# Kernel tuning notes

Hardware: AMD Instinct MI355X
Metric: run time of the kernel (lower is better)

The kernel has to match this reference:

```python
import math
import jax, jax.numpy as jnp
from jax import lax

D_MODEL = 1024
BATCH = 8
SEQ = 4096
DEPTH = 2
DEC_BATCH = 128
DEC_SEQ = 4
PAST_LEN = 16384

N_MIXERS = 2
HEAD_DIM = 64
A_HEADS = 12
A_KV_HEADS = 4
A_GROUP = A_HEADS // A_KV_HEADS
WINDOW = 128
BLOCK = 128
W_BUF = min(WINDOW, PAST_LEN)
B_WIDTH = 768
B_GROUPS = 4
B_GROUP_DIM = B_WIDTH // B_GROUPS
CHUNK = 128
X_HEADS = 4
X_WIDTH = X_HEADS * HEAD_DIM
N_MEM = 256
D_FF = 2816
CONV_W = 3
N_A = (DEPTH + 1) // 2
N_B = DEPTH // 2
A_Q = A_HEADS * HEAD_DIM
A_KV = A_KV_HEADS * HEAD_DIM
A_IN = A_Q + 2 * A_KV + X_WIDTH
A_OUT = A_Q + X_WIDTH
B_IN = 2 * B_WIDTH + X_WIDTH
B_OUT = B_WIDTH + X_WIDTH
EPS = 1e-6
NEG = -1e30


def rms_norm(x, g):
    xf = x.astype(jnp.float32)
    y = xf * lax.rsqrt(jnp.mean(xf * xf, axis=-1, keepdims=True) + EPS)
    return (y * g.astype(jnp.float32)).astype(x.dtype)


def alibi_slopes(n):
    def pow2(m):
        start = 2.0 ** (-8.0 / m)
        return [start ** (i + 1) for i in range(m)]
    p = 2 ** int(math.floor(math.log2(n)))
    s = pow2(p)
    if p < n:
        s = s + pow2(2 * p)[0::2][: n - p]
    return jnp.asarray(s, jnp.float32)


def sink_gqa_attention(q, k, v, dist, valid, slopes, sinks):
    *lead, nq, _, hd = q.shape
    qg = q.reshape(*lead, nq, A_KV_HEADS, A_GROUP, hd)
    s = jnp.einsum('...qhgd,...khd->...hgqk', qg, k).astype(jnp.float32) * (hd ** -0.5)
    s = s - slopes.reshape(A_KV_HEADS, A_GROUP, 1, 1) * dist[..., None, None, :, :]
    s = jnp.where(valid[..., None, None, :, :], s, NEG)
    sink = sinks.astype(jnp.float32).reshape(A_KV_HEADS, A_GROUP, 1, 1)
    m = jnp.maximum(jnp.max(s, axis=-1, keepdims=True), sink)
    e = jnp.exp(s - m)
    p = e / (jnp.sum(e, axis=-1, keepdims=True) + jnp.exp(sink - m))
    o = jnp.einsum('...hgqk,...khd->...qhgd', p.astype(v.dtype), v)
    return o.reshape(*lead, nq, A_HEADS * hd)


def swa_prompt(q, k, v, slopes, sinks):
    n, t = q.shape[:2]
    nb = t // BLOCK
    qb = q.reshape(n, nb, BLOCK, A_HEADS, HEAD_DIM)

    def band(x):
        xb = x.reshape(n, nb, BLOCK, A_KV_HEADS, HEAD_DIM)
        prev = jnp.pad(xb[:, :-1], ((0, 0), (1, 0), (0, 0), (0, 0), (0, 0)))
        return jnp.concatenate([prev, xb], axis=2)

    i = jnp.arange(BLOCK)[:, None]
    j = jnp.arange(2 * BLOCK)[None, :]
    d = i + BLOCK - j
    kpos = jnp.arange(nb)[:, None, None] * BLOCK - BLOCK + j[None]
    valid = (d >= 0) & (d < WINDOW) & (kpos >= 0)
    dist = jnp.broadcast_to(d.astype(jnp.float32), valid.shape)
    o = sink_gqa_attention(qb, band(k), band(v), dist[None], valid[None], slopes, sinks)
    return o.reshape(n, t, A_Q)


def swa_sample(q, k_new, v_new, k_buf, v_buf, slopes, sinks):
    s = q.shape[1]
    k = jnp.concatenate([k_buf, k_new], axis=1)
    v = jnp.concatenate([v_buf, v_new], axis=1)
    i = jnp.arange(s)[:, None]
    j = jnp.arange(W_BUF + s)[None, :]
    d = i + W_BUF - j
    valid = (d >= 0) & (d < WINDOW)
    o = sink_gqa_attention(q, k, v, d.astype(jnp.float32)[None], valid[None], slopes, sinks)
    return o, k[:, -W_BUF:], v[:, -W_BUF:]


def chunk_spatial_gate(u, vn, w_s, b_s):
    n, t, _ = vn.shape
    L = min(t, CHUNK)
    vc = vn.reshape(n, t // L, L, B_GROUPS, B_GROUP_DIM)
    w = jnp.tril(w_s[:, :L, :L])
    mixed = jnp.einsum('gij,ncjgd->ncigd', w, vc) + b_s[:, :L].T[None, None, :, :, None]
    return u * mixed.reshape(n, t, B_WIDTH)


def memory_kv(mem, g, w, kg):
    n, m, _ = mem.shape
    kv = rms_norm(mem, g) @ w
    mk, mv = jnp.split(kv, 2, axis=-1)
    mk = rms_norm(mk.reshape(n, m, X_HEADS, HEAD_DIM), kg)
    return mk, mv.reshape(n, m, X_HEADS, HEAD_DIM)


def memory_attention(q, mk, mv):
    n, t = q.shape[:2]
    s = jnp.einsum('nthd,nmhd->nhtm', q, mk).astype(jnp.float32) * (HEAD_DIM ** -0.5)
    p = jax.nn.softmax(s, axis=-1)
    o = jnp.einsum('nhtm,nmhd->nthd', p.astype(mv.dtype), mv)
    return o.reshape(n, t, X_WIDTH)


def conv_ffn(x, g, w_in, conv_w, conv_b, w_down, prefix):
    t = x.shape[1]
    gu = rms_norm(x, g) @ w_in
    a, up = jnp.split(gu, 2, axis=-1)
    full = jnp.concatenate([prefix, a], axis=1)
    c = conv_b + sum(conv_w[r] * full[:, r:r + t] for r in range(CONV_W))
    y = (jax.nn.silu(c) * up) @ w_down
    return y, full[:, -(CONV_W - 1):]


def run_group(x, p, is_prompt, mem=None, mem_k_in=None, mem_v_in=None,
              win_k_in=None, win_v_in=None, conv_in=None):
    n, t, _ = x.shape
    slopes = alibi_slopes(A_HEADS)
    win_k, win_v, chunk_v, mem_ks, mem_vs, convs = [], [], [], [], [], []
    for i in range(DEPTH):
        if is_prompt:
            mk, mv = memory_kv(mem, p['mem_norm_g'][i], p['w_mem_kv'][i], p['xk_norm'][i])
            mem_ks.append(mk)
            mem_vs.append(mv)
        else:
            mk, mv = mem_k_in[i], mem_v_in[i]
        h = rms_norm(x, p['norm1_g'][i])
        if i % N_MIXERS == 0:
            a = i // N_MIXERS
            z = h @ p['w_in_a'][a]
            q, k, v, xq = jnp.split(z, [A_Q, A_Q + A_KV, A_Q + 2 * A_KV], axis=-1)
            q = rms_norm(q.reshape(n, t, A_HEADS, HEAD_DIM), p['q_norm_a'][a])
            k = rms_norm(k.reshape(n, t, A_KV_HEADS, HEAD_DIM), p['k_norm_a'][a])
            v = v.reshape(n, t, A_KV_HEADS, HEAD_DIM)
            if is_prompt:
                o = swa_prompt(q, k, v, slopes, p['sinks_a'][a])
                nk, nv = k[:, t - W_BUF:], v[:, t - W_BUF:]
            else:
                o, nk, nv = swa_sample(q, k, v, win_k_in[a], win_v_in[a], slopes, p['sinks_a'][a])
            win_k.append(nk)
            win_v.append(nv)
            w_out = p['w_out_a'][a]
        else:
            b = i // N_MIXERS
            z = h @ p['w_in_b'][b]
            uv, xq = z[..., :2 * B_WIDTH], z[..., 2 * B_WIDTH:]
            u, v = jnp.split(jax.nn.gelu(uv, approximate=False), 2, axis=-1)
            vn = rms_norm(v, p['v_norm_b'][b])
            o = chunk_spatial_gate(u, vn, p['w_s_b'][b], p['b_s_b'][b])
            chunk_v.append(vn[:, ((t - 1) // CHUNK) * CHUNK:])
            w_out = p['w_out_b'][b]
        xq = rms_norm(xq.reshape(n, t, X_HEADS, HEAD_DIM), p['xq_norm'][i])
        xo = memory_attention(xq, mk, mv)
        x = x + jnp.concatenate([o, xo], axis=-1) @ w_out
        prefix = jnp.zeros((n, CONV_W - 1, D_FF), x.dtype) if is_prompt else conv_in[i]
        yf, cst = conv_ffn(x, p['norm2_g'][i], p['w_ffn_in'][i], p['conv_w'][i],
                           p['conv_b'][i], p['w_down'][i], prefix)
        convs.append(cst)
        x = x + yf
    return (x, jnp.stack(win_k), jnp.stack(win_v), jnp.stack(chunk_v),
            mem_ks, mem_vs, jnp.stack(convs))


def setup_inputs(seed: int = 0) -> dict:
    key = jax.random.key(seed)
    ks = jax.random.split(key, 32)
    f32 = jnp.float32
    res = (2 * DEPTH) ** -0.5

    def nrm(k, shape, scale):
        return jax.random.normal(k, shape, f32) * scale

    def gain(k, shape):
        return 1.0 + 0.02 * jax.random.normal(k, shape, f32)

    return {
        'x_prompt': nrm(ks[0], (BATCH, SEQ, D_MODEL), 1.0),
        'x_sample': nrm(ks[1], (DEC_BATCH, DEC_SEQ, D_MODEL), 1.0),
        'cache_win_k': nrm(ks[2], (N_A, DEC_BATCH, W_BUF, A_KV_HEADS, HEAD_DIM), 1.0),
        'cache_win_v': nrm(ks[3], (N_A, DEC_BATCH, W_BUF, A_KV_HEADS, HEAD_DIM), 1.0),
        'cache_mem_k': nrm(ks[4], (DEPTH, DEC_BATCH, N_MEM, X_HEADS, HEAD_DIM), 1.0),
        'cache_mem_v': nrm(ks[5], (DEPTH, DEC_BATCH, N_MEM, X_HEADS, HEAD_DIM), 1.0),
        'state_conv': nrm(ks[6], (DEPTH, DEC_BATCH, CONV_W - 1, D_FF), 1.0),
        'mem_prompt': nrm(ks[7], (BATCH, N_MEM, D_MODEL), 1.0),
        'norm1_g': gain(ks[8], (DEPTH, D_MODEL)),
        'norm2_g': gain(ks[9], (DEPTH, D_MODEL)),
        'mem_norm_g': gain(ks[10], (DEPTH, D_MODEL)),
        'w_in_a': nrm(ks[11], (N_A, D_MODEL, A_IN), D_MODEL ** -0.5),
        'q_norm_a': gain(ks[12], (N_A, HEAD_DIM)),
        'k_norm_a': gain(ks[13], (N_A, HEAD_DIM)),
        'sinks_a': nrm(ks[14], (N_A, A_HEADS), 0.5),
        'w_out_a': nrm(ks[15], (N_A, A_OUT, D_MODEL), A_OUT ** -0.5 * res),
        'w_in_b': nrm(ks[16], (N_B, D_MODEL, B_IN), D_MODEL ** -0.5),
        'v_norm_b': gain(ks[17], (N_B, B_WIDTH)),
        'w_s_b': nrm(ks[18], (N_B, B_GROUPS, CHUNK, CHUNK), CHUNK ** -0.5),
        'b_s_b': gain(ks[19], (N_B, B_GROUPS, CHUNK)),
        'w_out_b': nrm(ks[20], (N_B, B_OUT, D_MODEL), B_OUT ** -0.5 * res),
        'w_mem_kv': nrm(ks[21], (DEPTH, D_MODEL, 2 * X_WIDTH), D_MODEL ** -0.5),
        'xq_norm': gain(ks[22], (DEPTH, HEAD_DIM)),
        'xk_norm': gain(ks[23], (DEPTH, HEAD_DIM)),
        'w_ffn_in': nrm(ks[24], (DEPTH, D_MODEL, 2 * D_FF), D_MODEL ** -0.5),
        'conv_w': nrm(ks[25], (DEPTH, CONV_W, D_FF), CONV_W ** -0.5),
        'conv_b': nrm(ks[26], (DEPTH, D_FF), 0.02),
        'w_down': nrm(ks[27], (DEPTH, D_FF, D_MODEL), D_FF ** -0.5 * res),
    }


def reference(x_prompt, x_sample, cache_win_k, cache_win_v, cache_mem_k, cache_mem_v,
              state_conv, mem_prompt, norm1_g, norm2_g, mem_norm_g, w_in_a, q_norm_a,
              k_norm_a, sinks_a, w_out_a, w_in_b, v_norm_b, w_s_b, b_s_b, w_out_b,
              w_mem_kv, xq_norm, xk_norm, w_ffn_in, conv_w, conv_b, w_down):
    p = dict(norm1_g=norm1_g, norm2_g=norm2_g, mem_norm_g=mem_norm_g, w_in_a=w_in_a,
             q_norm_a=q_norm_a, k_norm_a=k_norm_a, sinks_a=sinks_a, w_out_a=w_out_a,
             w_in_b=w_in_b, v_norm_b=v_norm_b, w_s_b=w_s_b, b_s_b=b_s_b, w_out_b=w_out_b,
             w_mem_kv=w_mem_kv, xq_norm=xq_norm, xk_norm=xk_norm, w_ffn_in=w_ffn_in,
             conv_w=conv_w, conv_b=conv_b, w_down=w_down)
    (y_prompt, win_k_prompt, win_v_prompt, chunk_v_prompt, mem_ks, mem_vs,
     conv_prompt) = run_group(x_prompt, p, True, mem=mem_prompt)
    mem_k_prompt = jnp.stack(mem_ks)
    mem_v_prompt = jnp.stack(mem_vs)
    (y_sample, win_k_sample, win_v_sample, chunk_v_sample, _, _,
     conv_sample) = run_group(x_sample, p, False, mem_k_in=cache_mem_k, mem_v_in=cache_mem_v,
                              win_k_in=cache_win_k, win_v_in=cache_win_v, conv_in=state_conv)
    return (y_prompt, y_sample, win_k_prompt, win_v_prompt, chunk_v_prompt, mem_k_prompt,
            mem_v_prompt, conv_prompt, win_k_sample, win_v_sample, chunk_v_sample, conv_sample)
```

## Files before the change

### kernel.hip

```cpp
#include <hip/hip_runtime.h>
#include <hip/hip_cooperative_groups.h>
#include <cstdio>
#include <cstdint>
namespace cg = cooperative_groups;

#ifndef MK_N_LAUNCHES
#define MK_N_LAUNCHES 1
#endif

#ifndef DUP
#define DUP -1
#endif
#define LAS __attribute__((address_space(3)))
typedef unsigned short bf16_t;
typedef short bf16x8 __attribute__((ext_vector_type(8)));
typedef short s16x4 __attribute__((ext_vector_type(4)));
typedef float f32x4 __attribute__((ext_vector_type(4)));
typedef float f32x2 __attribute__((ext_vector_type(2)));
typedef float f32x16 __attribute__((ext_vector_type(16)));
typedef unsigned u32x4 __attribute__((ext_vector_type(4)));
typedef unsigned u32x2 __attribute__((ext_vector_type(2)));
typedef __bf16 bf16x2_t __attribute__((ext_vector_type(2)));

constexpr int DM = 1024, NBATCH = 8, SEQ = 4096, MP = NBATCH * SEQ, NDEC = 128, DSEQ = 4, MS = NDEC * DSEQ, M = MP + MS;
constexpr int NMEM = 256, MMEM = NBATCH * NMEM;
constexpr int DFF = 2816, NFF = 2 * DFF;
constexpr int NINA = 1536, NINB = 1792;
constexpr float EPS = 1e-6f;
constexpr float LOG2E = 1.4426950408889634f;
constexpr int NPHASE = 11;

constexpr size_t O_Y = 0, O_WKP = 34078720, O_WVP = 34340864, O_CVP = 34603008, O_MKP = 35389440, O_MVP = 36438016, O_CONVP = 37486592,
                 O_WKS = 37576704, O_WVS = 41771008, O_CVS = 45965312, O_CONVS = 46358528, O_END = 47800320;

constexpr size_t MiB = 1u << 20;
constexpr size_t WS_SSQ = 0, WS_GT = 1 * MiB;
constexpr size_t WS_WINA = 2 * MiB, WS_WOUTA = 5 * MiB, WS_WINB = 7 * MiB, WS_WOUTB = 11 * MiB, WS_WMKV = 13 * MiB, WS_WFFN = 15 * MiB,
                 WS_WDOWN = 37 * MiB, WS_WST = 48 * MiB;
constexpr size_t WS_MEMB = 50 * MiB, WS_MK = 54 * MiB, WS_MV = 56 * MiB;
constexpr size_t WS_XB = 58 * MiB;
constexpr size_t WS_H = 124 * MiB;
constexpr size_t WS_Q = WS_H, WS_K = WS_Q + (size_t)M * 768 * 2, WS_V = WS_K + (size_t)M * 256 * 2, WS_XQ = WS_V + (size_t)M * 256 * 2,
                 WS_O = WS_XQ + (size_t)M * 256 * 2, WS_U = WS_O + (size_t)M * 1024 * 2, WS_GV = WS_U + (size_t)M * 768 * 2;
constexpr size_t WS_SIDE = 384 * MiB, SIDE_N = (size_t)128 * 2 * DFF;
constexpr size_t WS_END = WS_SIDE + 3 * SIDE_N * 4;
static_assert(WS_GV + (size_t)M * 768 * 2 <= WS_SIDE && WS_H + (size_t)M * DFF * 2 <= WS_SIDE, "mixer buffers / hidden below the side buffers");
static_assert(WS_END <= 512 * MiB, "ws");

namespace pg8 {
constexpr int BM = 256, BK = 64, HALF = 128, HTB = HALF * BK * 2, STAGE_BYTES = 8 * HTB, NXCD = 8, WGM = 8;
__host__ __device__ __forceinline__ int lds_byte(int r, int c) { const int st = (r >> 4) * 2 + (c >> 5), rr = r & 15, cc = c & 31, ob = rr * 64 + cc * 2; return st * 1024 + (ob ^ (((ob >> 9) & 1) << 5)); }
__host__ __device__ __forceinline__ void stage_rc(int b, int& R, int& C) { const int st = b / 1024, sb = b % 1024, swz = sb ^ (((sb >> 9) & 1) << 5); R = (st >> 1) * 16 + swz / 64; C = (st & 1) * 32 + (swz % 64) / 2; }
__host__ __device__ __forceinline__ int perm32(int rho) { const int n = rho >> 4, i = rho & 15; return 8 * (i >> 2) + 4 * n + (i & 3); }

struct Unit { int pm, pn; };
struct Gemm { const bf16_t* A; const bf16_t* Bt; int lda, K; };

struct StaticOrder {
    int nM, nN, nwg, G, c;
    __device__ void init(int Mr, int N, int G_, int c_) { nM = Mr / BM; nN = N / BM; nwg = nM * nN; G = G_; c = c_; }
    __device__ bool next(int i, Unit& u) const {
        const long L = (long)i * G + c; if (L >= nwg) return false;
        int wgid = (int)L; { const int q = nwg / NXCD, r = nwg % NXCD, xcd = wgid % NXCD, off = wgid / NXCD; wgid = (xcd < r ? xcd * (q + 1) : r * (q + 1) + (xcd - r) * q) + off; }
        const int nig = WGM * nN, gid = wgid / nig, fm = gid * WGM, gsz = (nM - fm) < WGM ? (nM - fm) : WGM;
        u.pm = fm + ((wgid % nig) % gsz); u.pn = (wgid % nig) / gsz; return true;
    }
};

template <class Epi, bool ALIGN_EPI, bool SP2>
__device__ __forceinline__ void gemm_phase(LAS unsigned char* lds, const Gemm g, const StaticOrder& S, const Epi& E) {
    const int tid = threadIdx.x, wid = __builtin_amdgcn_readfirstlane(tid >> 6), lane = tid & 63, wr = wid >> 2, wc = wid & 3, fr = lane & 15, fq = lane >> 4;
    const int K = g.K, nt = K / BK, lda = g.lda;
    unsigned voffA[2], voffB[2];
#pragma unroll
    for (int i = 0; i < 2; ++i) { int R, C; stage_rc(tid * 16 + i * 8192, R, C); const int Rb = (R & ~31) + perm32(R & 31);
        voffA[i] = (unsigned)(R * lda + C) * 2u; voffB[i] = (unsigned)(Rb * K + C) * 2u; }
    const size_t kstep = (size_t)(BK * 2);
    const size_t hstepA = (size_t)HALF * lda * 2, hstepB = (size_t)HALF * K * 2;
    const size_t tstepA = 2 * hstepA, tstepB = 2 * hstepB;
    const unsigned ldsw = (unsigned)wid * 1024u;
    const int aoff = lds_byte(wr * 64 + fr, fq * 8), boff = lds_byte(wc * 32 + fr, fq * 8);
#define PG8_SA(b, h) (((b) * 2 + (h)) * HTB)
#define PG8_SB(b, h) ((4 + (b) * 2 + (h)) * HTB)
#define PG8_STAGE(bufoff, gbase, voff) do { _Pragma("unroll") for (int _i = 0; _i < 2; ++_i) \
        __builtin_amdgcn_global_load_lds((const unsigned*)((const char*)(gbase) + (voff)[_i]), (LAS unsigned*)(lds + (bufoff) + ldsw + _i * 8192), 16, 0, 0); } while (0)
#define PG8_LDA(dst, b, h) do { _Pragma("unroll") for (int m = 0; m < 4; ++m) _Pragma("unroll") for (int k = 0; k < 2; ++k) dst[m][k] = *(const LAS bf16x8*)(lds + PG8_SA(b, h) + aoff + m * 2048 + k * 1024); } while (0)
#define PG8_LDB(dst, b, h) do { _Pragma("unroll") for (int n = 0; n < 2; ++n) _Pragma("unroll") for (int k = 0; k < 2; ++k) dst[n][k] = *(const LAS bf16x8*)(lds + PG8_SB(b, h) + boff + n * 2048 + k * 1024); } while (0)
#define PG8_MMA(ai, bj, At, Bt) do { __builtin_amdgcn_s_setprio(1); _Pragma("unroll") for (int m = 0; m < 4; ++m) _Pragma("unroll") for (int n = 0; n < 2; ++n) _Pragma("unroll") for (int k = 0; k < 2; ++k) \
        acc[ai][bj][m][n] = __builtin_amdgcn_mfma_f32_16x16x32_bf16(Bt[n][k], At[m][k], acc[ai][bj][m][n], 0, 0, 0); __builtin_amdgcn_s_setprio(0); } while (0)
#define PG8_WAIT_V(n) asm volatile("s_waitcnt vmcnt(" #n ")" ::: "memory")
#define PG8_WAIT_L(n) asm volatile("s_waitcnt lgkmcnt(" #n ")" ::: "memory")
#define PG8_BAR __builtin_amdgcn_s_barrier()
#define PG8_SCHED __builtin_amdgcn_sched_barrier(0)
    Unit cur, nxt; int ui = 0;
    if (!S.next(0, cur)) return;
    f32x4 acc[2][2][4][2];
#pragma unroll
    for (int a = 0; a < 2; ++a)
#pragma unroll
        for (int b = 0; b < 2; ++b)
#pragma unroll
            for (int m = 0; m < 4; ++m)
#pragma unroll
                for (int n = 0; n < 2; ++n) acc[a][b][m][n] = (f32x4){0.f, 0.f, 0.f, 0.f};
    bf16x8 At[4][2], B0[2][2], B1[2][2];
    const char* cA = (const char*)g.A + (size_t)cur.pm * tstepA; const char* cB = (const char*)g.Bt + (size_t)cur.pn * tstepB;
    if constexpr (SP2) {
        PG8_STAGE(PG8_SB(0, 0), cB, voffB); PG8_STAGE(PG8_SB(0, 1), cB + hstepB, voffB); PG8_STAGE(PG8_SA(0, 0), cA, voffA); PG8_STAGE(PG8_SA(0, 1), cA + hstepA, voffA);
        if (wr == 1) PG8_BAR;
        PG8_WAIT_V(2); PG8_BAR;
        PG8_STAGE(PG8_SB(1, 0), cB + kstep, voffB); PG8_STAGE(PG8_SA(1, 0), cA + kstep, voffA); PG8_STAGE(PG8_SB(1, 1), cB + hstepB + kstep, voffB);
        PG8_WAIT_V(6); PG8_BAR;
    } else {
        PG8_STAGE(PG8_SB(0, 0), cB, voffB); PG8_STAGE(PG8_SA(0, 0), cA, voffA); PG8_STAGE(PG8_SB(0, 1), cB + hstepB, voffB); PG8_STAGE(PG8_SA(0, 1), cA + hstepA, voffA);
        if (wr == 1) PG8_BAR;
        PG8_WAIT_V(4); PG8_BAR;
        PG8_STAGE(PG8_SB(1, 0), cB + kstep, voffB); PG8_STAGE(PG8_SA(1, 0), cA + kstep, voffA); PG8_STAGE(PG8_SB(1, 1), cB + hstepB + kstep, voffB);
        PG8_WAIT_V(6); PG8_BAR;
    }
// ... 82 lines not shown
    const f32x2 s = (v * v) * (-0.72134752044f);
    f32x2 e; e.x = __builtin_amdgcn_exp2f(s.x); e.y = __builtin_amdgcn_exp2f(s.y);
    const f32x2 m = v * (q * e), r = v - m;
    f32x2 o; o.x = v.x < 0.f ? m.x : r.x; o.y = v.y < 0.f ? m.y : r.y; return o;
}
__device__ __forceinline__ f32x4 gelu4(f32x4 v) { const f32x2 a = gelu_pk((f32x2){v[0], v[1]}), b = gelu_pk((f32x2){v[2], v[3]}); return (f32x4){a.x, a.y, b.x, b.y}; }
__device__ __forceinline__ float dot4(f32x4 v) { return (v[0] * v[0] + v[1] * v[1]) + (v[2] * v[2] + v[3] * v[3]); }
__device__ __forceinline__ unsigned short f2bf_s(float f) { return (unsigned short)(cvtpk(f, 0.f) & 0xffffu); }
__device__ __forceinline__ float alibi_slope(int h) { return h < 8 ? exp2f(-(float)(h + 1)) : exp2f(-0.5f - (float)(h - 8)); }

struct Params {
    const float* in[28];
    float* out;
    unsigned char* ws;
    int ph_lo, ph_hi;
};

#define EPI_ARGS const f32x4 (&acc)[2][2][4][2], const Unit& u, int wr, int wc, int fr, int fq
#define FOR_AI_M _Pragma("unroll") for (int ai = 0; ai < 2; ++ai) _Pragma("unroll") for (int m = 0; m < 4; ++m)
#define BIG_ROWS(E) do { const int row0_ = u.pm * 256 + wr * 64 + fr; FOR_AI_M { f32x4 v_[2][2]; \
    _Pragma("unroll") for (int bj = 0; bj < 2; ++bj) _Pragma("unroll") for (int n = 0; n < 2; ++n) v_[bj][n] = acc[ai][bj][m][n]; \
    (E).row(v_, row0_ + ai * 128 + m * 16, u.pn, wc, fq); } } while (0)

__device__ __forceinline__ void head_norm(f32x4 (&v)[2][2], const float* gp, int fq) {
    float ss = (dot4(v[0][0]) + dot4(v[0][1])) + (dot4(v[1][0]) + dot4(v[1][1]));
    ss += __shfl_xor(ss, 16); ss += __shfl_xor(ss, 32);
    const float inv = rsqrtf(ss * (1.f / 64.f) + EPS);
#pragma unroll
    for (int bj = 0; bj < 2; ++bj)
#pragma unroll
        for (int n = 0; n < 2; ++n) { const f32x4 g = *(const f32x4*)(gp + 32 * bj + 8 * fq + 4 * n); v[bj][n] = v[bj][n] * inv * g; }
}

struct EpiInA {
    const float* ssq; bf16_t* Qb; const float* gt; float* out;
    __device__ __forceinline__ void row(f32x4 (&v)[2][2], int row, int pn, int wc, int fq) const {
        const int typ = pn < 3 ? 0 : pn - 2;
        const size_t doff = typ == 0 ? 0 : (size_t)M * 768 + (size_t)(typ - 1) * M * 256;
        const int ld = typ == 0 ? 768 : 256, cb = typ == 0 ? (pn * 4 + wc) * 64 : wc * 64;
        const float rs = rsqrtf(ssq[row] * (1.f / 1024.f) + EPS);
#pragma unroll
        for (int bj = 0; bj < 2; ++bj)
#pragma unroll
            for (int n = 0; n < 2; ++n) v[bj][n] = v[bj][n] * rs;
        if (typ != 2) head_norm(v, gt + typ * 64, fq);
#pragma unroll
        for (int bj = 0; bj < 2; ++bj) *(u32x4*)(Qb + doff + (size_t)row * ld + cb + 32 * bj + 8 * fq) = pack8(v[bj][0], v[bj][1]);
        if (typ == 1 || typ == 2) {
            long wo = -1;
            if (row >= MP) { const int ns = row - MP; wo = (long)O_WKS + (long)(typ - 1) * (long)(O_WVS - O_WKS) + (long)((ns >> 2) * 128 + 124 + (ns & 3)) * 256; }
            else if ((row & 4095) >= 3968) { const int b = row >> 12, t = row & 4095; wo = (long)O_WKP + (long)(typ - 1) * (long)(O_WVP - O_WKP) + (long)(b * 128 + t - 3968) * 256; }
            if (wo >= 0) { float* wout = out + wo;
#pragma unroll
                for (int bj = 0; bj < 2; ++bj)
#pragma unroll
                    for (int n = 0; n < 2; ++n) *(f32x4*)(wout + wc * 64 + 32 * bj + 8 * fq + 4 * n) = v[bj][n];
            }
        }
    }
    __device__ __forceinline__ void operator()(EPI_ARGS) const { BIG_ROWS(*this); }
};

struct EpiMemKV {
    const float* ssq; const float* xk; float *outk, *outv; bf16_t *MK, *MV;
    __device__ __forceinline__ void row(f32x4 (&v)[2][2], int row, int pn, int wc, int fq) const {
        const int layer = pn >> 1; const bool isv = pn & 1;
        float* of = (isv ? outv : outk) + (size_t)layer * MMEM * 256; bf16_t* ob = (isv ? MV : MK) + (size_t)layer * MMEM * 256;
        const float rs = rsqrtf(ssq[row] * (1.f / 1024.f) + EPS);
#pragma unroll
        for (int bj = 0; bj < 2; ++bj)
#pragma unroll
            for (int n = 0; n < 2; ++n) v[bj][n] = v[bj][n] * rs;
        if (!isv) head_norm(v, xk + layer * 64, fq);
#pragma unroll
        for (int bj = 0; bj < 2; ++bj) {
            const size_t o = (size_t)row * 256 + wc * 64 + 32 * bj + 8 * fq;
            *(u32x4*)(ob + o) = pack8(v[bj][0], v[bj][1]);
            *(f32x4*)(of + o) = v[bj][0]; *(f32x4*)(of + o + 4) = v[bj][1];
        }
    }
    __device__ __forceinline__ void operator()(EPI_ARGS) const { BIG_ROWS(*this); }
};

struct EpiRes {
    const float* xin_p; const float* xin_s; float* xout; bf16_t* xb; float* ssq;
    __device__ __forceinline__ void row(f32x4 (&v)[2][2], int row, int pn, int wc, int fq) const {
        const int col0 = pn * 256 + wc * 32 + 8 * fq;
        const float* src = (row < MP ? xin_p + (size_t)row * DM : xin_s + (size_t)(row - MP) * DM) + col0;
        float ss = 0.f;
#pragma unroll
        for (int bj = 0; bj < 2; ++bj) {
            const f32x4 x0 = *(const f32x4*)(src + 128 * bj) + v[bj][0], x1 = *(const f32x4*)(src + 128 * bj + 4) + v[bj][1];
            float* o = xout + (size_t)row * DM + col0 + 128 * bj;
            *(f32x4*)o = x0; *(f32x4*)(o + 4) = x1;
            if (xb) *(u32x4*)(xb + (size_t)row * DM + col0 + 128 * bj) = pack8(x0, x1);
            ss += dot4(x0) + dot4(x1);
        }
        if (ssq) { ss += __shfl_xor(ss, 16); ss += __shfl_xor(ss, 32); if (fq == 0) atomicAdd(ssq + row, ss); }
    }
    __device__ __forceinline__ void operator()(EPI_ARGS) const { BIG_ROWS(*this); }
};

template <int CTRL> __device__ __forceinline__ float dpp_f(float x) { return __int_as_float(__builtin_amdgcn_update_dpp(0, __float_as_int(x), CTRL, 0xf, 0xf, false)); }
__device__ __forceinline__ float silu_f(float c) { return c * __builtin_amdgcn_rcpf(1.f + __builtin_amdgcn_exp2f(-c * LOG2E)); }

struct EpiFfnConv {
    const float* ssq; bf16_t* H; const float* cw; const float* cbp; float* side; float* convp; LAS float* xch;
    __device__ __forceinline__ void operator()(EPI_ARGS) const {
        const int pm = u.pm, ts = pm & 15, col0 = u.pn * 128 + wc * 32 + 8 * fq;
        const int rowbase = pm * 256 + wr * 64 + fr;
        if (fr >= 14) {
#pragma unroll
            for (int ai = 0; ai < 2; ++ai) {
                const float rs = rsqrtf(ssq[rowbase + ai * 128 + 48] * (1.f / 1024.f) + EPS);
                LAS float* x = xch + ((2 * ai + wr) * 2 + (fr - 14)) * 128 + wc * 32 + 8 * fq;
                *(LAS f32x4*)x = acc[ai][0][3][0] * rs; *(LAS f32x4*)(x + 4) = acc[ai][0][3][1] * rs;
            }
        }
        asm volatile("s_waitcnt lgkmcnt(0)" ::: "memory"); __builtin_amdgcn_s_barrier(); asm volatile("" ::: "memory");
        float w0[8], w1[8], w2[8], cb[8];
#pragma unroll
        for (int e = 0; e < 8; ++e) { w0[e] = cw[col0 + e]; w1[e] = cw[DFF + col0 + e]; w2[e] = cw[2 * DFF + col0 + e]; cb[e] = cbp[col0 + e]; }
#pragma unroll
        for (int ai = 0; ai < 2; ++ai) {
            const int blk = 2 * ai + wr;
            float prev[8];
            if (blk > 0) { const LAS float* x = xch + ((blk - 1) * 2 + (fr >= 14 ? fr - 14 : 0)) * 128 + wc * 32 + 8 * fq; const f32x4 p0 = *(const LAS f32x4*)x, p1 = *(const LAS f32x4*)(x + 4);
#pragma unroll
                for (int e = 0; e < 4; ++e) { prev[e] = p0[e]; prev[4 + e] = p1[e]; } }
            else {
#pragma unroll
                for (int e = 0; e < 8; ++e) prev[e] = 0.f; }
#pragma unroll
            for (int m = 0; m < 4; ++m) {
                const int row = rowbase + ai * 128 + m * 16;
                const float rs = rsqrtf(ssq[row] * (1.f / 1024.f) + EPS);
                float a[8], c[8], h[8], up[8];
#pragma unroll
                for (int e = 0; e < 8; ++e) { a[e] = acc[ai][0][m][e >> 2][e & 3] * rs; up[e] = acc[ai][1][m][e >> 2][e & 3] * rs; }
#pragma unroll
                for (int e = 0; e < 8; ++e) {
                    const float s1 = fr == 15 ? prev[e] : a[e], s2 = fr >= 14 ? prev[e] : a[e];
                    const float p1 = dpp_f<0x121>(s1), p2 = dpp_f<0x122>(s2);
                    c[e] = cb[e] + w0[e] * p2 + w1[e] * p1 + w2[e] * a[e];
                    h[e] = silu_f(c[e]) * up[e];
                }
                u32x4 w; w.x = cvtpk(h[0], h[1]); w.y = cvtpk(h[2], h[3]); w.z = cvtpk(h[4], h[5]); w.w = cvtpk(h[6], h[7]);
                *(u32x4*)(H + (size_t)row * DFF + col0) = w;
                if (ai == 0 && m == 0) { if (wr == 0 && ts > 0 && fr < 2) { float* d = side + (size_t)(pm * 2 + fr) * DFF + col0;
                        *(f32x4*)d = (f32x4){c[0], c[1], c[2], c[3]}; *(f32x4*)(d + 4) = (f32x4){c[4], c[5], c[6], c[7]};
                        *(f32x4*)(d + SIDE_N) = (f32x4){up[0], up[1], up[2], up[3]}; *(f32x4*)(d + SIDE_N + 4) = (f32x4){up[4], up[5], up[6], up[7]}; } }
                if (ai == 1 && m == 3) { if (wr == 1 && fr >= 14) { float* d = ts < 15 ? side + 2 * SIDE_N + (size_t)(pm * 2 + fr - 14) * DFF + col0 : convp + (size_t)((pm >> 4) * 2 + fr - 14) * DFF + col0;
                        *(f32x4*)d = (f32x4){a[0], a[1], a[2], a[3]}; *(f32x4*)(d + 4) = (f32x4){a[4], a[5], a[6], a[7]}; } }
#pragma unroll
                for (int e = 0; e < 8; ++e) prev[e] = a[e];
            }
        }
    }
};
__device__ __forceinline__ void ffn_fixup(const Params& P, int layer, const pg8::StaticOrder& S) {
    bf16_t* H = (bf16_t*)(P.ws + WS_H); const float* side = (const float*)(P.ws + WS_SIDE); const float* cw = P.in[25] + (size_t)layer * 3 * DFF;
    Unit u; int last = -1;
    for (int i = 0; S.next(i, u); ++i) {
        const int pm = u.pm; if ((pm & 15) == 0 || pm == last) continue; last = pm;
        for (int c4 = threadIdx.x; c4 < DFF / 4; c4 += 512) { const int col = 4 * c4;
            const f32x4 cp0 = *(const f32x4*)(side + (size_t)(pm * 2) * DFF + col), cp1 = *(const f32x4*)(side + (size_t)(pm * 2 + 1) * DFF + col);
            const f32x4 u0 = *(const f32x4*)(side + SIDE_N + (size_t)(pm * 2) * DFF + col), u1 = *(const f32x4*)(side + SIDE_N + (size_t)(pm * 2 + 1) * DFF + col);
            const f32x4 am2 = *(const f32x4*)(side + 2 * SIDE_N + (size_t)((pm - 1) * 2) * DFF + col), am1 = *(const f32x4*)(side + 2 * SIDE_N + (size_t)((pm - 1) * 2 + 1) * DFF + col);
            const f32x4 w0 = *(const f32x4*)(cw + col), w1 = *(const f32x4*)(cw + DFF + col);
            const f32x4 c0 = cp0 + w0 * am2 + w1 * am1, c1 = cp1 + w0 * am1;
            u32x2 h0, h1;
            h0.x = cvtpk(silu_f(c0[0]) * u0[0], silu_f(c0[1]) * u0[1]); h0.y = cvtpk(silu_f(c0[2]) * u0[2], silu_f(c0[3]) * u0[3]);
            h1.x = cvtpk(silu_f(c1[0]) * u1[0], silu_f(c1[1]) * u1[1]); h1.y = cvtpk(silu_f(c1[2]) * u1[2], silu_f(c1[3]) * u1[3]);
            *(u32x2*)(H + (size_t)(pm * 256) * DFF + col) = h0; *(u32x2*)(H + (size_t)(pm * 256 + 1) * DFF + col) = h1; }
    }
    asm volatile("s_waitcnt vmcnt(0)" ::: "memory"); __syncthreads();
}

struct EpiInB {
    const float* ssq; bf16_t *U, *GV, *XQ; const float* xg; float* ssqv;
    __device__ __forceinline__ void row(f32x4 (&v)[2][2], int row, int pn, int wc, int fq) const {
// ... 403 lines not shown
        const LAS unsigned char* Kl = lds + wave * 65536;
        attn_mem(qf, ao, Kl, Kl + 32768, wsf, stg);
        if (lane < 32) { const int q = lane >> 3, ch = lane & 7;
            *(u32x4*)(Og + (size_t)(MP + 4 * n + q) * DM + 768 + h * 64 + ch * 8) = *(const LAS u32x4*)(stg + q * 64 + ch * 8); }
        asm volatile("s_waitcnt lgkmcnt(0)" ::: "memory");
    }
    __syncthreads();
}

__device__ __forceinline__ void unit_gmlp_prompt(const Params& P, LAS unsigned char* lds, int b, int c) {
    const int tid = threadIdx.x, lane = tid & 63, wave = __builtin_amdgcn_readfirstlane(tid >> 6), r32 = lane & 31, hi = lane >> 5;
    const bf16_t* U = (const bf16_t*)(P.ws + WS_U); const bf16_t* GV = (const bf16_t*)(P.ws + WS_GV); bf16_t* Og = (bf16_t*)(P.ws + WS_O);
    const bf16_t* WST = (const bf16_t*)(P.ws + WS_WST); const float* ssqv = (const float*)(P.ws + WS_SSQ) + 4 * M;
    const float* vg = P.in[17]; const float* bs = P.in[19]; float* cvp = P.out + O_CVP;
    const int rowb = b * SEQ + c * 128;
    const int ib = wave & 3, cb0 = 3 * (wave >> 2);
#pragma unroll 1
    for (int g = 0; g < 4; ++g) {
        for (int idx = tid; idx < 128 * 24; idx += 512) {
            const int j = idx / 24, ch = idx % 24; const int row = rowb + j, col = g * 192 + ch * 8;
            const float rv = rsqrtf(ssqv[row] * (1.f / 768.f) + EPS);
            const u32x4 w = *(const u32x4*)(GV + (size_t)row * 768 + col);
            const f32x4 g0 = *(const f32x4*)(vg + col), g1 = *(const f32x4*)(vg + col + 4);
            f32x4 v0 = (f32x4){bflo(w.x), bfhi(w.x), bflo(w.y), bfhi(w.y)}, v1 = (f32x4){bflo(w.z), bfhi(w.z), bflo(w.w), bfhi(w.w)};
            v0 = v0 * rv * g0; v1 = v1 * rv * g1;
            *(LAS u32x4*)(lds + j * 384 + ch * 16) = pack8(v0, v1);
            if (c == 31) { float* o = cvp + (size_t)(b * 128 + j) * 768 + col; *(f32x4*)o = v0; *(f32x4*)(o + 4) = v1; }
        }
        __syncthreads();
        f32x16 acc[3];
#pragma unroll
        for (int i = 0; i < 3; ++i)
#pragma unroll
            for (int r = 0; r < 16; ++r) acc[i][r] = 0.f;
        const int nks = 2 * (ib + 1);
#pragma unroll 1
        for (int ks = 0; ks < nks; ++ks) {
            const bf16x8 af = *(const bf16x8*)(WST + (size_t)(g * 128 + 32 * ib + r32) * 128 + 16 * ks + 8 * hi);
            const int j0 = 16 * ks + 8 * hi + ((lane & 15) >> 2);
#pragma unroll
            for (int i = 0; i < 3; ++i) {
                const int col = 32 * (cb0 + i) + 16 * ((lane >> 4) & 1) + 4 * (lane & 3);
                const s16x4 lo = vtr(lds + j0 * 384 + col * 2), hh = vtr(lds + (j0 + 4) * 384 + col * 2);
                const bf16x8 vf = (bf16x8){lo[0], lo[1], lo[2], lo[3], hh[0], hh[1], hh[2], hh[3]};
                acc[i] = __builtin_amdgcn_mfma_f32_32x32x16_bf16(af, vf, acc[i], 0, 0, 0);
            }
        }
        LAS float* stg = (LAS float*)(lds + 49152 + wave * 4096);
#pragma unroll 1
        for (int i = 0; i < 3; ++i) {
            const f32x16 a = i == 0 ? acc[0] : i == 1 ? acc[1] : acc[2];
#pragma unroll
            for (int r = 0; r < 16; ++r) { const int q = crow(r, hi); stg[q * 32 + r32] = a[r] + bs[g * 128 + 32 * ib + q]; }
            asm volatile("s_waitcnt lgkmcnt(0)" ::: "memory");
            const int q = lane >> 1, hf = lane & 1; const size_t ro = (size_t)(rowb + 32 * ib + q); const int col = g * 192 + 32 * (cb0 + i) + 16 * hf;
            const u32x4 u0 = *(const u32x4*)(U + ro * 768 + col), u1 = *(const u32x4*)(U + ro * 768 + col + 8);
            const LAS f32x4* sp = (const LAS f32x4*)(stg + q * 32 + 16 * hf);
            const f32x4 m0 = sp[0], m1 = sp[1], m2 = sp[2], m3 = sp[3];
            u32x4 o0, o1;
            o0.x = cvtpk(bflo(u0.x) * m0[0], bfhi(u0.x) * m0[1]); o0.y = cvtpk(bflo(u0.y) * m0[2], bfhi(u0.y) * m0[3]); o0.z = cvtpk(bflo(u0.z) * m1[0], bfhi(u0.z) * m1[1]); o0.w = cvtpk(bflo(u0.w) * m1[2], bfhi(u0.w) * m1[3]);
            o1.x = cvtpk(bflo(u1.x) * m2[0], bfhi(u1.x) * m2[1]); o1.y = cvtpk(bflo(u1.y) * m2[2], bfhi(u1.y) * m2[3]); o1.z = cvtpk(bflo(u1.z) * m3[0], bfhi(u1.z) * m3[1]); o1.w = cvtpk(bflo(u1.w) * m3[2], bfhi(u1.w) * m3[3]);
            *(u32x4*)(Og + ro * DM + col) = o0; *(u32x4*)(Og + ro * DM + col + 8) = o1;
            asm volatile("s_waitcnt lgkmcnt(0)" ::: "memory");
        }
        __syncthreads();
    }
}

__device__ __forceinline__ void gmlp_sample(const Params& P, int G, int bid) {
    const bf16_t* U = (const bf16_t*)(P.ws + WS_U); const bf16_t* GV = (const bf16_t*)(P.ws + WS_GV); bf16_t* Og = (bf16_t*)(P.ws + WS_O);
    const float* ssqv = (const float*)(P.ws + WS_SSQ) + 4 * M; const float* vg = P.in[17]; const float* wsb = P.in[18]; const float* bs = P.in[19]; float* cvs = P.out + O_CVS;
    for (int i = bid * 512 + threadIdx.x; i < NDEC * 768; i += G * 512) {
        const int n = i / 768, col = i % 768, g = col / 192; float vn[4];
#pragma unroll
        for (int s = 0; s < 4; ++s) { const int row = MP + 4 * n + s; vn[s] = bf2f(GV[(size_t)row * 768 + col]) * rsqrtf(ssqv[row] * (1.f / 768.f) + EPS) * vg[col]; cvs[(size_t)(4 * n + s) * 768 + col] = vn[s]; }
#pragma unroll
        for (int s = 0; s < 4; ++s) { float mx = bs[g * 128 + s];
#pragma unroll
            for (int j = 0; j < 4; ++j) if (j <= s) mx += wsb[(size_t)(g * 128 + s) * 128 + j] * vn[j];
            const int row = MP + 4 * n + s; Og[(size_t)row * DM + col] = f2bf_s(bf2f(U[(size_t)row * 768 + col]) * mx); }
    }
}


__global__ void __launch_bounds__(512, 2) mk_fwd(Params P) {
    extern __shared__ __attribute__((aligned(16))) unsigned char lds_raw[];
    LAS unsigned char* lds = (LAS unsigned char*)lds_raw;
    const int tid = threadIdx.x, wave = __builtin_amdgcn_readfirstlane(tid >> 6);
    const int G = gridDim.x, bid = blockIdx.x;
    LAS float* wsf = (LAS float*)(lds + WSF_OFF) + wave * 64;
    unsigned char* ws = P.ws;
    float* ssq = (float*)(ws + WS_SSQ);
    bf16_t* XB = (bf16_t*)(ws + WS_XB);
    cg::grid_group grid = cg::this_grid();
    const int lo = P.ph_lo, hi = P.ph_hi;
#ifndef PH_MASK
#define PH_MASK 0x1fff
#endif
#define IN(k) (((PH_MASK >> (k)) & 1) && lo <= (k) && (k) < hi)
#define SEAM(k) do { if (IN(k) && IN((k) + 1)) grid.sync(); } while (0)

    if (IN(0)) { for (int rep = 0; rep < (DUP == 0 ? 2 : 1); ++rep) p0_prologue(P, lds, G, bid); }
    SEAM(0);
    const int gwave = bid * 8 + wave, NW = G * 8;
    const bf16_t* XBs = XB;
    if (IN(1)) {
        EpiInA E{ssq, (bf16_t*)(ws + WS_Q), (const float*)(ws + WS_GT), P.out};
        { pg8::Gemm g{XB, (const bf16_t*)(ws + WS_WINA), DM, DM}; pg8::StaticOrder S; S.init(MP, NINA, G, bid);
          pg8::gemm_phase<EpiInA, true, true>(lds, g, S, E); }
        { pg8::Gemm g{(const bf16_t*)(ws + WS_MEMB), (const bf16_t*)(ws + WS_WMKV), DM, DM}; pg8::StaticOrder S; S.init(MMEM, 1024, G, bid);
          EpiMemKV E2{ssq + 5 * M, P.in[23], P.out + O_MKP, P.out + O_MVP, (bf16_t*)(ws + WS_MK), (bf16_t*)(ws + WS_MV)};
          pg8::gemm_phase<EpiMemKV, true, true>(lds, g, S, E2); }
        if (bid >= 32) sample_gemm<4, 4>(lds, XBs, DM, (const bf16_t*)(ws + WS_WINA), 6, E, bid - 32, G - 32);
    }
    SEAM(1);
    if (IN(2)) {
        for (int rep = 0; rep < (DUP == 2 ? 2 : 1); ++rep)
        for (int uidx = bid; uidx < 1536; uidx += G) {
            if (uidx < 512) unit_swa_prompt(P, lds, wsf, uidx >> 6, (uidx >> 2) & 15, uidx & 3);
            else if (uidx < 1024) { const int v = uidx - 512; unit_mem_prompt(P, lds, wsf, 0, v >> 6, (v >> 2) & 15, v & 3); }
            else if (uidx < 1280) { const int v = uidx - 1024; unit_mem_sample(P, lds, wsf, 0, v >> 1, v & 1); }
            else { const int v = uidx - 1280; unit_swa_sample(P, lds, wsf, v >> 1, v & 1); }
        }
    }
    SEAM(2);
    if (IN(3)) {
        pg8::Gemm g{(const bf16_t*)(ws + WS_O), (const bf16_t*)(ws + WS_WOUTA), DM, DM}; pg8::StaticOrder S; S.init(MP, DM, G, bid);
        EpiRes E{P.in[0], P.in[1], P.out + O_Y, XB, ssq + M};
        pg8::gemm_phase<EpiRes, true, true>(lds, g, S, E);
        sample_gemm<2, 4>(lds, (const bf16_t*)(ws + WS_O), DM, (const bf16_t*)(ws + WS_WOUTA), 4, E, bid, G);
    }
    SEAM(3);
    if (IN(4)) {
        pg8::Gemm g{XB, (const bf16_t*)(ws + WS_WFFN), DM, DM}; pg8::StaticOrder S; S.init(MP, NFF, G, bid);
        EpiFfnConv E{ssq + M, (bf16_t*)(ws + WS_H), P.in[25], P.in[26], (float*)(ws + WS_SIDE), P.out + O_CONVP, (LAS float*)(lds + RING_BYTES)};
        pg8::gemm_phase<EpiFfnConv, true, true>(lds, g, S, E);
        sample_ffn(P, lds, 0, ssq + M, bid, G);
    }
    SEAM(4);
    if (IN(5)) {
        pg8::Gemm g{(const bf16_t*)(ws + WS_H), (const bf16_t*)(ws + WS_WDOWN), DFF, DFF}; pg8::StaticOrder S; S.init(MP, DM, G, bid);
        ffn_fixup(P, 0, S);
        EpiRes E{P.out + O_Y, P.out + O_Y + (size_t)MP * DM, P.out + O_Y, XB, ssq + 2 * M};
        pg8::gemm_phase<EpiRes, true, true>(lds, g, S, E);
        sample_gemm<2, 11>(lds, (const bf16_t*)(ws + WS_H), DFF, (const bf16_t*)(ws + WS_WDOWN), 4, E, bid, G);
    }
    SEAM(5);
    if (IN(6)) {
        pg8::Gemm g{XB, (const bf16_t*)(ws + WS_WINB), DM, DM}; pg8::StaticOrder S; S.init(MP, NINB, G, bid);
        EpiInB E{ssq + 2 * M, (bf16_t*)(ws + WS_U), (bf16_t*)(ws + WS_GV), (bf16_t*)(ws + WS_XQ), P.in[22] + 64, ssq + 4 * M};
        pg8::gemm_phase<EpiInB, true, true>(lds, g, S, E);
        if (bid >= G / 2) sample_gemm<4, 4>(lds, XBs, DM, (const bf16_t*)(ws + WS_WINB), 7, E, bid - G / 2, G - G / 2);
    }
    SEAM(6);
    if (IN(7)) {
        for (int rep = 0; rep < (DUP == 7 ? 2 : 1); ++rep)
        for (int uidx = bid; uidx < 1024; uidx += G) {
            if (uidx < 256) unit_gmlp_prompt(P, lds, uidx >> 5, uidx & 31);
            else if (uidx < 768) { const int v = uidx - 256; unit_mem_prompt(P, lds, wsf, 1, v >> 6, (v >> 2) & 15, v & 3); }
            else { const int v = uidx - 768; unit_mem_sample(P, lds, wsf, 1, v >> 1, v & 1); }
        }
        gmlp_sample(P, G, bid);
    }
    SEAM(7);
    if (IN(8)) {
        pg8::Gemm g{(const bf16_t*)(ws + WS_O), (const bf16_t*)(ws + WS_WOUTB), DM, DM}; pg8::StaticOrder S; S.init(MP, DM, G, bid);
        EpiRes E{P.out + O_Y, P.out + O_Y + (size_t)MP * DM, P.out + O_Y, XB, ssq + 3 * M};
        pg8::gemm_phase<EpiRes, true, true>(lds, g, S, E);
        sample_gemm<2, 4>(lds, (const bf16_t*)(ws + WS_O), DM, (const bf16_t*)(ws + WS_WOUTB), 4, E, bid, G);
    }
    SEAM(8);
    if (IN(9)) {
        pg8::Gemm g{XB, (const bf16_t*)(ws + WS_WFFN) + (size_t)NFF * DM, DM, DM}; pg8::StaticOrder S; S.init(MP, NFF, G, bid);
        EpiFfnConv E{ssq + 3 * M, (bf16_t*)(ws + WS_H), P.in[25] + 3 * DFF, P.in[26] + DFF, (float*)(ws + WS_SIDE), P.out + O_CONVP + (size_t)NBATCH * 2 * DFF, (LAS float*)(lds + RING_BYTES)};
        pg8::gemm_phase<EpiFfnConv, true, true>(lds, g, S, E);
        sample_ffn(P, lds, 1, ssq + 3 * M, bid, G);
    }
    SEAM(9);
    if (IN(10)) {
        pg8::Gemm g{(const bf16_t*)(ws + WS_H), (const bf16_t*)(ws + WS_WDOWN) + (size_t)DM * DFF, DFF, DFF}; pg8::StaticOrder S; S.init(MP, DM, G, bid);
        ffn_fixup(P, 1, S);
        EpiRes E{P.out + O_Y, P.out + O_Y + (size_t)MP * DM, P.out + O_Y, nullptr, nullptr};
        pg8::gemm_phase<EpiRes, true, true>(lds, g, S, E);
        sample_gemm<2, 11>(lds, (const bf16_t*)(ws + WS_H), DFF, (const bf16_t*)(ws + WS_WDOWN) + (size_t)DM * DFF, 4, E, bid, G);
    }
#undef IN
#undef SEAM
}

extern "C" void kernel_launch(void* const* d_in, const int* in_sizes, int n_in, void* d_out, int out_size, void* d_ws, size_t ws_size, hipStream_t stream) {
    static int grid = 0;
    if (grid == 0) {
        if (n_in != 28 || (size_t)out_size != O_END || ws_size < WS_END) { fprintf(stderr, "kernel_launch: unexpected shapes: n_in %d out %d ws %zu (need %zu)\n", n_in, out_size, ws_size, (size_t)WS_END); grid = -1; return; }
        int dev = 0, cus = 0, per_cu = 0;
        hipGetDevice(&dev); hipDeviceGetAttribute(&cus, hipDeviceAttributeMultiprocessorCount, dev);
        if (hipFuncSetAttribute((const void*)mk_fwd, hipFuncAttributeMaxDynamicSharedMemorySize, LDS_BYTES) != hipSuccess) { fprintf(stderr, "kernel_launch: hipFuncSetAttribute failed\n"); grid = -1; return; }
        hipOccupancyMaxActiveBlocksPerMultiprocessor(&per_cu, (const void*)mk_fwd, 512, LDS_BYTES);
        (void)hipGetLastError();
        if (per_cu < 1) { fprintf(stderr, "kernel_launch: occupancy query says %d blocks per CU\n", per_cu); per_cu = 1; }
        grid = cus;
    }
    if (grid < 0) return;
    Params p{};
    for (int i = 0; i < 28; ++i) p.in[i] = (const float*)d_in[i];
    p.out = (float*)d_out; p.ws = (unsigned char*)d_ws;
#if MK_N_LAUNCHES == 1
    p.ph_lo = 0; p.ph_hi = NPHASE;
    void* args[] = {&p};
    hipError_t e = hipLaunchCooperativeKernel((const void*)mk_fwd, dim3(grid), dim3(512), args, LDS_BYTES, stream);
    if (e != hipSuccess) fprintf(stderr, "cooperative launch failed: %s (grid %d)\n", hipGetErrorString(e), grid);
#else
    for (int ph = 0; ph < NPHASE; ++ph) {
        p.ph_lo = ph; p.ph_hi = ph + 1;
        hipLaunchKernelGGL(mk_fwd, dim3(grid), dim3(512), LDS_BYTES, stream, p);
    }
#endif
}
```

Measured before the change: 2.237 ms.

## Keep residual stream in bf16 between layers and add hierarchical XCD-aware grid barrier

The residual-add epilogues now read and write the residual as bf16 in the XB buffer for the intermediate phases. Only the first projection reads the fp32 inputs and only the final down-projection writes the fp32 output, which cuts fp32 read/write traffic across phases. Separately, cooperative grid.sync between phases (except the first) is replaced by a custom two-level barrier. It counts arrivals per XCD, then across XCDs, using atomics in a workspace control region that is zeroed by a memset each launch. The barrier has a spin timeout. Keeping the residual in bf16 introduces rounding error that accumulates across layers.

```diff
diff --git a/kernel.hip b/kernel.hip
--- a/kernel.hip
+++ b/kernel.hip
@@ -34,7 +34,7 @@
                  O_WKS = 37576704, O_WVS = 41771008, O_CVS = 45965312, O_CONVS = 46358528, O_END = 47800320;
 
 constexpr size_t MiB = 1u << 20;
-constexpr size_t WS_SSQ = 0, WS_GT = 1 * MiB;
+constexpr size_t WS_SSQ = 0, WS_GT = 1 * MiB, WS_CTL = 1 * MiB + 65536, CTL_BYTES = 16384;
 constexpr size_t WS_WINA = 2 * MiB, WS_WOUTA = 5 * MiB, WS_WINB = 7 * MiB, WS_WOUTB = 11 * MiB, WS_WMKV = 13 * MiB, WS_WFFN = 15 * MiB,
                  WS_WDOWN = 37 * MiB, WS_WST = 48 * MiB;
 constexpr size_t WS_MEMB = 50 * MiB, WS_MK = 54 * MiB, WS_MV = 56 * MiB;
@@ -283,21 +283,22 @@
     __device__ __forceinline__ void operator()(EPI_ARGS) const { BIG_ROWS(*this); }
 };
 
+template <bool IN32, bool OUT32>
 struct EpiRes {
     const float* xin_p; const float* xin_s; float* xout; bf16_t* xb; float* ssq;
     __device__ __forceinline__ void row(f32x4 (&v)[2][2], int row, int pn, int wc, int fq) const {
         const int col0 = pn * 256 + wc * 32 + 8 * fq;
-        const float* src = (row < MP ? xin_p + (size_t)row * DM : xin_s + (size_t)(row - MP) * DM) + col0;
         float ss = 0.f;
 #pragma unroll
         for (int bj = 0; bj < 2; ++bj) {
-            const f32x4 x0 = *(const f32x4*)(src + 128 * bj) + v[bj][0], x1 = *(const f32x4*)(src + 128 * bj + 4) + v[bj][1];
-            float* o = xout + (size_t)row * DM + col0 + 128 * bj;
-            *(f32x4*)o = x0; *(f32x4*)(o + 4) = x1;
-            if (xb) *(u32x4*)(xb + (size_t)row * DM + col0 + 128 * bj) = pack8(x0, x1);
-            ss += dot4(x0) + dot4(x1);
-        }
-        if (ssq) { ss += __shfl_xor(ss, 16); ss += __shfl_xor(ss, 32); if (fq == 0) atomicAdd(ssq + row, ss); }
+            f32x4 x0, x1;
+            if (IN32) { const float* src = (row < MP ? xin_p + (size_t)row * DM : xin_s + (size_t)(row - MP) * DM) + col0 + 128 * bj; x0 = *(const f32x4*)src; x1 = *(const f32x4*)(src + 4); }
+            else { const u32x4 w = *(const u32x4*)(xb + (size_t)row * DM + col0 + 128 * bj); x0 = (f32x4){bflo(w.x), bfhi(w.x), bflo(w.y), bfhi(w.y)}; x1 = (f32x4){bflo(w.z), bfhi(w.z), bflo(w.w), bfhi(w.w)}; }
+            x0 += v[bj][0]; x1 += v[bj][1];
+            if (OUT32) { float* o = xout + (size_t)row * DM + col0 + 128 * bj; *(f32x4*)o = x0; *(f32x4*)(o + 4) = x1; }
+            else { *(u32x4*)(xb + (size_t)row * DM + col0 + 128 * bj) = pack8(x0, x1); ss += dot4(x0) + dot4(x1); }
+        }
+        if (!OUT32) { ss += __shfl_xor(ss, 16); ss += __shfl_xor(ss, 32); if (fq == 0) atomicAdd(ssq + row, ss); }
     }
     __device__ __forceinline__ void operator()(EPI_ARGS) const { BIG_ROWS(*this); }
 };
@@ -867,6 +868,67 @@
     }
 }
 
+#define XB_TMO      128
+#define XB_XCNT(j)  (256  + 64 * (j))
+#define XB_XSUB(j)  (1280 + 64 * (j))
+#define XB_XGEN(j)  (2304 + 64 * (j))
+#define XB_TOP      3328
+#define XB_TOPGEN   3392
+#define XCD_BAR_WORDS 3456
+#define XB_SPIN_CAP (1u << 22)
+__device__ __forceinline__ unsigned xb_ld(unsigned* p)              { return __hip_atomic_load(p, __ATOMIC_RELAXED, __HIP_MEMORY_SCOPE_AGENT); }
+__device__ __forceinline__ unsigned xb_add(unsigned* p, unsigned v) { return __hip_atomic_fetch_add(p, v, __ATOMIC_RELAXED, __HIP_MEMORY_SCOPE_AGENT); }
+__device__ __forceinline__ unsigned xb_xcc_id() { return (unsigned)__builtin_amdgcn_s_getreg((3 << 11) | 20) & 0xFu; }
+#define XB_SPIN(cond, bar) do { unsigned _sp = 0; while (cond) { __builtin_amdgcn_s_sleep(1); \
+    if ((++_sp & 255u) == 0u) { if (xb_ld(&(bar)[XB_TMO])) break; if (_sp > XB_SPIN_CAP) { atomicAdd(&(bar)[XB_TMO], 1u); break; } } } } while (0)
+struct XcdBarrier { unsigned* bar; unsigned x; volatile LAS unsigned* st; };
+__device__ __forceinline__ XcdBarrier xcd_barrier_post(unsigned* bar, volatile LAS unsigned* st) {
+    XcdBarrier b; b.bar = bar; b.x = xb_xcc_id(); b.st = st;
+    if (threadIdx.x == 0) (void)xb_add(&bar[XB_XCNT(b.x)], 1u);
+    return b;
+}
+__device__ __forceinline__ void xcd_barrier_complete(unsigned* bar, unsigned x, unsigned& nloc, unsigned& nx) {
+    const unsigned G = gridDim.x * gridDim.y * gridDim.z;
+    unsigned sum, cnt, mine, sp = 0u;
+    for (;;) {
+        sum = 0u; cnt = 0u; mine = 0u;
+#pragma unroll
+        for (unsigned j = 0; j < 16; ++j) { const unsigned c = xb_ld(&bar[XB_XCNT(j)]); sum += c; cnt += (c > 0u) ? 1u : 0u; mine = (j == x) ? c : mine; }
+        if (sum == G) break;
+        __builtin_amdgcn_s_sleep(1);
+        if ((++sp & 255u) == 0u) { if (xb_ld(&bar[XB_TMO])) break; if (sp > XB_SPIN_CAP) { atomicAdd(&bar[XB_TMO], 1u); break; } }
+    }
+    nloc = mine > 0u ? mine : 1u; nx = cnt > 0u ? cnt : 1u;
+}
+__device__ __forceinline__ void xcd_barrier(const XcdBarrier& b) {
+    asm volatile("s_waitcnt vmcnt(0)" ::: "memory");
+    __syncthreads();
+    if (threadIdx.x == 0) {
+        unsigned* bar = b.bar;
+        __builtin_amdgcn_s_waitcnt(0);
+        unsigned nloc = b.st[0], nx = b.st[1];
+        if (nloc == 0u) { xcd_barrier_complete(bar, b.x, nloc, nx); b.st[0] = nloc; b.st[1] = nx; }
+        const unsigned old = xb_add(&bar[XB_XSUB(b.x)], 1u);
+        const unsigned gen = old / nloc;
+        if (old + 1u == (gen + 1u) * nloc) {
+            __builtin_amdgcn_fence(__ATOMIC_RELEASE, "agent");
+            asm volatile("s_waitcnt vmcnt(0)" ::: "memory");
+            const unsigned og = xb_add(&bar[XB_TOP], 1u);
+            const unsigned tg = og / nx;
+            if (og + 1u == (tg + 1u) * nx) xb_add(&bar[XB_TOPGEN], 1u);
+            else XB_SPIN(xb_ld(&bar[XB_TOPGEN]) == tg, bar);
+            __builtin_amdgcn_fence(__ATOMIC_ACQUIRE, "agent");
+            xb_add(&bar[XB_XGEN(b.x)], 1u);
+            asm volatile("s_waitcnt vmcnt(0)" ::: "memory");
+        } else {
+            XB_SPIN(xb_ld(&bar[XB_XGEN(b.x)]) == gen, bar);
+            __builtin_amdgcn_fence(__ATOMIC_ACQUIRE, "agent");
+            asm volatile("s_waitcnt vmcnt(0)" ::: "memory");
+        }
+    }
+    __syncthreads();
+}
+
 
 __global__ void __launch_bounds__(512, 2) mk_fwd(Params P) {
     extern __shared__ __attribute__((aligned(16))) unsigned char lds_raw[];
@@ -883,7 +945,14 @@
 #define PH_MASK 0x1fff
 #endif
 #define IN(k) (((PH_MASK >> (k)) & 1) && lo <= (k) && (k) < hi)
-#define SEAM(k) do { if (IN(k) && IN((k) + 1)) grid.sync(); } while (0)
+#ifndef USE_XCD_BAR
+#define USE_XCD_BAR 1
+#endif
+    volatile LAS unsigned* bst = (volatile LAS unsigned*)(lds + RING_BYTES + 16128);
+    if (tid < 2) bst[tid] = 0u;
+    __syncthreads();
+    XcdBarrier xbar = xcd_barrier_post((unsigned*)(ws + WS_CTL), bst);
+#define SEAM(k) do { if (IN(k) && IN((k) + 1)) { if (!USE_XCD_BAR || (k) == 0) grid.sync(); else xcd_barrier(xbar); } } while (0)
 
     if (IN(0)) { for (int rep = 0; rep < (DUP == 0 ? 2 : 1); ++rep) p0_prologue(P, lds, G, bid); }
     SEAM(0);
@@ -911,8 +980,8 @@
     SEAM(2);
     if (IN(3)) {
         pg8::Gemm g{(const bf16_t*)(ws + WS_O), (const bf16_t*)(ws + WS_WOUTA), DM, DM}; pg8::StaticOrder S; S.init(MP, DM, G, bid);
-        EpiRes E{P.in[0], P.in[1], P.out + O_Y, XB, ssq + M};
-        pg8::gemm_phase<EpiRes, true, true>(lds, g, S, E);
+        EpiRes<true, false> E{P.in[0], P.in[1], nullptr, XB, ssq + M};
+        pg8::gemm_phase<EpiRes<true, false>, true, true>(lds, g, S, E);
         sample_gemm<2, 4>(lds, (const bf16_t*)(ws + WS_O), DM, (const bf16_t*)(ws + WS_WOUTA), 4, E, bid, G);
     }
     SEAM(3);
@@ -926,8 +995,8 @@
     if (IN(5)) {
         pg8::Gemm g{(const bf16_t*)(ws + WS_H), (const bf16_t*)(ws + WS_WDOWN), DFF, DFF}; pg8::StaticOrder S; S.init(MP, DM, G, bid);
         ffn_fixup(P, 0, S);
-        EpiRes E{P.out + O_Y, P.out + O_Y + (size_t)MP * DM, P.out + O_Y, XB, ssq + 2 * M};
-        pg8::gemm_phase<EpiRes, true, true>(lds, g, S, E);
+        EpiRes<false, false> E{nullptr, nullptr, nullptr, XB, ssq + 2 * M};
+        pg8::gemm_phase<EpiRes<false, false>, true, true>(lds, g, S, E);
         sample_gemm<2, 11>(lds, (const bf16_t*)(ws + WS_H), DFF, (const bf16_t*)(ws + WS_WDOWN), 4, E, bid, G);
     }
     SEAM(5);
@@ -950,8 +1019,8 @@
     SEAM(7);
     if (IN(8)) {
         pg8::Gemm g{(const bf16_t*)(ws + WS_O), (const bf16_t*)(ws + WS_WOUTB), DM, DM}; pg8::StaticOrder S; S.init(MP, DM, G, bid);
-        EpiRes E{P.out + O_Y, P.out + O_Y + (size_t)MP * DM, P.out + O_Y, XB, ssq + 3 * M};
-        pg8::gemm_phase<EpiRes, true, true>(lds, g, S, E);
+        EpiRes<false, false> E{nullptr, nullptr, nullptr, XB, ssq + 3 * M};
+        pg8::gemm_phase<EpiRes<false, false>, true, true>(lds, g, S, E);
         sample_gemm<2, 4>(lds, (const bf16_t*)(ws + WS_O), DM, (const bf16_t*)(ws + WS_WOUTB), 4, E, bid, G);
     }
     SEAM(8);
@@ -965,8 +1034,8 @@
     if (IN(10)) {
         pg8::Gemm g{(const bf16_t*)(ws + WS_H), (const bf16_t*)(ws + WS_WDOWN) + (size_t)DM * DFF, DFF, DFF}; pg8::StaticOrder S; S.init(MP, DM, G, bid);
         ffn_fixup(P, 1, S);
-        EpiRes E{P.out + O_Y, P.out + O_Y + (size_t)MP * DM, P.out + O_Y, nullptr, nullptr};
-        pg8::gemm_phase<EpiRes, true, true>(lds, g, S, E);
+        EpiRes<false, true> E{nullptr, nullptr, P.out + O_Y, XB, nullptr};
+        pg8::gemm_phase<EpiRes<false, true>, true, true>(lds, g, S, E);
         sample_gemm<2, 11>(lds, (const bf16_t*)(ws + WS_H), DFF, (const bf16_t*)(ws + WS_WDOWN) + (size_t)DM * DFF, 4, E, bid, G);
     }
 #undef IN
@@ -986,6 +1055,7 @@
         grid = cus;
     }
     if (grid < 0) return;
+    if (hipMemsetAsync((char*)d_ws + WS_CTL, 0, CTL_BYTES, stream) != hipSuccess) { fprintf(stderr, "kernel_launch: memset failed\n"); return; }
     Params p{};
     for (int i = 0; i < 28; ++i) p.in[i] = (const float*)d_in[i];
     p.out = (float*)d_out; p.ws = (unsigned char*)d_ws;
```

Result: faster. 1.906 ms (-14.8%).
